# Kernel optimization log

Measured on AMD Instinct MI355X. Metric: run time of the kernel, lower is better.

Reference implementation:

```python
"""Hybrid decoder trunk: short gated convolution layers (A) followed by stick-breaking attention layers (B) that share one cross-layer K/V (YOCO-style). Every layer also cross-attends into 256 memory tokens.

Inputs:  x   (BATCH, SEQ, D_MODEL) float32 residual stream
         mem (BATCH, N_MEM, D_MODEL) float32 memory tokens
         per-layer parameters, stacked along a leading layer axis
Output:  (BATCH, SEQ, D_MODEL) final-RMSNorm'd residual stream
"""
import math
import jax, jax.numpy as jnp
from jax import lax

D_MODEL = 1024
BATCH = 4
SEQ = 4096
DEPTH = 4

N_MEM = 256
HEAD_DIM = 64
MIX_WIDTH = D_MODEL
MEM_HEADS = 4
MEM_WIDTH = MEM_HEADS * HEAD_DIM
MAIN_WIDTH = MIX_WIDTH - MEM_WIDTH
SB_HEADS = MAIN_WIDTH // HEAD_DIM
CONV_WIDTH = 3
D_FF = -(-8 * D_MODEL // (3 * 256)) * 256
N_A_LAYERS = DEPTH // 2
N_B_LAYERS = DEPTH - N_A_LAYERS
BLOCK_Q = 128
EPS = 1e-6


def rmsnorm(x, g):
    xf = x.astype(jnp.float32)
    y = xf * lax.rsqrt(jnp.mean(xf * xf, axis=-1, keepdims=True) + EPS)
    return (y * g.astype(jnp.float32)).astype(x.dtype)


def causal_short_conv(u, w):
    c = u.shape[-1]
    return lax.conv_general_dilated(
        u, w[:, None, :].astype(u.dtype), window_strides=(1,),
        padding=[(CONV_WIDTH - 1, 0)],
        dimension_numbers=("NWC", "WIO", "NWC"),
        feature_group_count=c)


def memory_cross_attention(q, mem_k, mem_v):
    scale = 1.0 / math.sqrt(HEAD_DIM)
    s = jnp.einsum("bshd,bmhd->bhsm", q.astype(jnp.float32), mem_k.astype(jnp.float32)) * scale
    p = jax.nn.softmax(s, axis=-1)
    o = jnp.einsum("bhsm,bmhd->bshd", p, mem_v.astype(jnp.float32))
    return o.astype(q.dtype)


def stick_breaking_attention(q, k, v):
    b, s_len, h, d = q.shape
    scale = 1.0 / math.sqrt(d)
    qh = jnp.transpose(q, (0, 2, 1, 3)).astype(jnp.float32)
    kh = jnp.transpose(k, (0, 2, 1, 3)).astype(jnp.float32)
    vh = jnp.transpose(v, (0, 2, 1, 3)).astype(jnp.float32)
    outs = []
    for blk in range(s_len // BLOCK_Q):
        start = blk * BLOCK_Q
        end = start + BLOCK_Q
        qb = qh[:, :, start:end]
        kb = kh[:, :, :end]
        vb = vh[:, :, :end]
        z = jnp.einsum("bhtd,bhsd->bhts", qb, kb) * scale
        t_idx = start + jnp.arange(BLOCK_Q)[:, None]
        s_idx = jnp.arange(end)[None, :]
        causal = s_idx < t_idx
        log_not = jnp.where(causal, jax.nn.log_sigmoid(-z), 0.0)
        tail = lax.cumsum(log_not, axis=3, reverse=True) - log_not
        log_a = jax.nn.log_sigmoid(z) + tail
        a = jnp.where(causal, jnp.exp(log_a), 0.0)
        outs.append(jnp.einsum("bhts,bhsd->bhtd", a, vb))
    o = jnp.concatenate(outs, axis=2)
    return jnp.transpose(o, (0, 2, 1, 3)).astype(q.dtype)


def swiglu(h, w_gate, w_up, w_down):
    return (jax.nn.silu(h @ w_gate) * (h @ w_up)) @ w_down


def setup_inputs(seed: int = 0) -> dict:
    key = jax.random.key(seed)
    ks = jax.random.split(key, 16)
    f32 = jnp.float32

    def nrm(k, shape, fan_in):
        return jax.random.normal(k, shape, f32) * (fan_in ** -0.5)

    def gain(k, shape):
        return jnp.ones(shape, f32) + 0.02 * jax.random.normal(k, shape, f32)

    x = jax.random.normal(ks[0], (BATCH, SEQ, D_MODEL), f32)
    mem = jax.random.normal(ks[1], (BATCH, N_MEM, D_MODEL), f32)
    return {
        "x": x,
        "mem": mem,
        "mix_norm": gain(ks[2], (DEPTH, D_MODEL)),
        "a_in": nrm(ks[3], (N_A_LAYERS, D_MODEL, 3 * MAIN_WIDTH + MEM_WIDTH), D_MODEL),
        "conv_w": nrm(ks[4], (N_A_LAYERS, CONV_WIDTH, MAIN_WIDTH), CONV_WIDTH),
        "b_in": nrm(ks[5], (N_B_LAYERS, D_MODEL, MAIN_WIDTH + MEM_WIDTH), D_MODEL),
        "kv_norm": gain(ks[6], (D_MODEL,)),
        "w_kv_shared": nrm(ks[7], (D_MODEL, 2 * MAIN_WIDTH), D_MODEL),
        "w_mem_kv": nrm(ks[8], (DEPTH, D_MODEL, 2 * MEM_WIDTH), D_MODEL),
        "w_o": nrm(ks[9], (DEPTH, MIX_WIDTH, D_MODEL), MIX_WIDTH),
        "ffn_norm": gain(ks[10], (DEPTH, D_MODEL)),
        "w_gate": nrm(ks[11], (DEPTH, D_MODEL, D_FF), D_MODEL),
        "w_up": nrm(ks[12], (DEPTH, D_MODEL, D_FF), D_MODEL),
        "w_down": nrm(ks[13], (DEPTH, D_FF, D_MODEL), D_FF),
        "mem_norm": gain(ks[14], (D_MODEL,)),
        "final_norm": gain(ks[15], (D_MODEL,)),
    }


def reference(x, mem, mix_norm, a_in, conv_w, b_in, kv_norm, w_kv_shared, w_mem_kv,
              w_o, ffn_norm, w_gate, w_up, w_down, mem_norm, final_norm):
    b, s_len, _ = x.shape
    m_len = mem.shape[1]
    mem_n = rmsnorm(mem, mem_norm)
    k_sh = None
    v_sh = None
    for i in range(DEPTH):
        h = rmsnorm(x, mix_norm[i])
        mkv = (mem_n @ w_mem_kv[i]).reshape(b, m_len, 2, MEM_HEADS, HEAD_DIM)
        mem_k, mem_v = mkv[:, :, 0], mkv[:, :, 1]
        if i < N_A_LAYERS:
            p = h @ a_in[i]
            b_gate = p[..., :MAIN_WIDTH]
            c_gate = p[..., MAIN_WIDTH:2 * MAIN_WIDTH]
            u = p[..., 2 * MAIN_WIDTH:3 * MAIN_WIDTH]
            q_mem = p[..., 3 * MAIN_WIDTH:]
            y_main = b_gate * causal_short_conv(c_gate * u, conv_w[i])
        else:
            j = i - N_A_LAYERS
            p = h @ b_in[j]
            q_sb = p[..., :MAIN_WIDTH].reshape(b, s_len, SB_HEADS, HEAD_DIM)
            q_mem = p[..., MAIN_WIDTH:]
            y_main = stick_breaking_attention(q_sb, k_sh, v_sh).reshape(b, s_len, MAIN_WIDTH)
        y_mem = memory_cross_attention(
            q_mem.reshape(b, s_len, MEM_HEADS, HEAD_DIM), mem_k, mem_v
        ).reshape(b, s_len, MEM_WIDTH)
        x = x + jnp.concatenate([y_main, y_mem], axis=-1) @ w_o[i]
        x = x + swiglu(rmsnorm(x, ffn_norm[i]), w_gate[i], w_up[i], w_down[i])
        if i == N_A_LAYERS - 1:
            kv = (rmsnorm(x, kv_norm) @ w_kv_shared).reshape(b, s_len, 2, SB_HEADS, HEAD_DIM)
            k_sh, v_sh = kv[:, :, 0], kv[:, :, 1]
    return rmsnorm(x, final_norm)
```

## Files before the change

kernel.hip:

```cpp
#include <hip/hip_runtime.h>
#include <hip/hip_cooperative_groups.h>
#include <cstdio>
#include <cstdint>
namespace cg = cooperative_groups;

#define LAS __attribute__((address_space(3)))
typedef unsigned short bf16_t;
typedef short bf16x8 __attribute__((ext_vector_type(8)));
typedef short s16x4 __attribute__((ext_vector_type(4)));
typedef float f32x4 __attribute__((ext_vector_type(4)));
typedef float f32x16 __attribute__((ext_vector_type(16)));
typedef unsigned u32x4 __attribute__((ext_vector_type(4)));
typedef unsigned u32x2 __attribute__((ext_vector_type(2)));

constexpr int SEQ = 4096, NB = 4, TT = NB * SEQ, DM = 1024, NMEM = 256, MROWS = NB * NMEM, FF = 2816, MAINW = 768, MEMW = 256, NHSB = 12, NHM = 4;
constexpr int PA = 2560;
constexpr int PB = 1024;
constexpr float EPS = 1e-6f, LOG2E = 1.4426950408889634f, LN2 = 0.6931471805599453f;

constexpr size_t MiB = 1u << 20;
constexpr size_t WS_CTL = 0, CTL_ZERO_BYTES = 65536;
constexpr size_t WS_SSQX = 1 * MiB;
constexpr size_t WS_SSQM = 2 * MiB;
constexpr size_t WS_MEMB = 3 * MiB;
constexpr size_t WS_MK = 5 * MiB;
constexpr size_t WS_MVT = 7 * MiB;
constexpr size_t WS_MKVW = 9 * MiB;
constexpr size_t WS_WSLOT = 13 * MiB, SLOT_BYTES = 24 * MiB;
constexpr size_t SL_WIN = 0, SL_WO = 5 * MiB, SL_WGU = 7 * MiB, SL_WD = 18 * MiB;
constexpr size_t WS_XB = 61 * MiB;
constexpr size_t WS_KSH = 93 * MiB;
constexpr size_t WS_VT = 117 * MiB;
constexpr size_t WS_PACT = 141 * MiB;
constexpr size_t WS_END = 229 * MiB;

constexpr int NWAVES = 8, LDS_BYTES = 147456;

namespace pg8 {
constexpr int BM = 256, BK = 64, HALF = 128, HTB = HALF * BK * 2, STAGE_BYTES = 8 * HTB, NXCD = 8, WGM = 8;
__host__ __device__ __forceinline__ int lds_byte(int r, int c) { const int st = (r >> 4) * 2 + (c >> 5), rr = r & 15, cc = c & 31, ob = rr * 64 + cc * 2; return st * 1024 + (ob ^ (((ob >> 9) & 1) << 5)); }
__host__ __device__ __forceinline__ void stage_rc(int b, int& R, int& C) { const int st = b / 1024, sb = b % 1024, swz = sb ^ (((sb >> 9) & 1) << 5); R = (st >> 1) * 16 + swz / 64; C = (st & 1) * 32 + (swz % 64) / 2; }
__host__ __device__ __forceinline__ int perm32(int rho) { const int n = rho >> 4, i = rho & 15; return 8 * (i >> 2) + 4 * n + (i & 3); }

struct Unit { int pm, pn; };
struct Gemm { const bf16_t* A; const bf16_t* Bt; int M, N, K, lda; };

struct StaticOrder {
    int nM, nN, nwg, G, c;
    __host__ __device__ void init(int M, int N, int G_, int c_) { nM = M / BM; nN = N / BM; nwg = nM * nN; G = G_; c = c_; }
    __host__ __device__ bool next(int i, Unit& u) const {
        const long L = (long)i * G + c; if (L >= nwg) return false;
        int wgid = (int)L; { const int q = nwg / NXCD, r = nwg % NXCD, xcd = wgid % NXCD, off = wgid / NXCD; wgid = (xcd < r ? xcd * (q + 1) : r * (q + 1) + (xcd - r) * q) + off; }
        const int nig = WGM * nN, gid = wgid / nig, fm = gid * WGM, gsz = (nM - fm) < WGM ? (nM - fm) : WGM;
        u.pm = fm + ((wgid % nig) % gsz); u.pn = (wgid % nig) / gsz; return true;
    }
};

typedef float f32x2_t __attribute__((ext_vector_type(2))); typedef __bf16 bf16x2_t __attribute__((ext_vector_type(2)));
__device__ __forceinline__ unsigned cvt_pk_bf16(float lo, float hi) { const f32x2_t v = {lo, hi}; const bf16x2_t b = __builtin_convertvector(v, bf16x2_t); return __builtin_bit_cast(unsigned, b); }

__device__ __forceinline__ float row_rs(const float* ssq, int row, int fq) {
    const f32x4 p = *(const f32x4*)(ssq + (size_t)row * 16 + 4 * fq);
    float s = (p[0] + p[1]) + (p[2] + p[3]);
    s += __shfl_xor(s, 16); s += __shfl_xor(s, 32);
    return __builtin_amdgcn_rsqf(s * (1.0f / 1024.0f) + EPS);
}
__device__ __forceinline__ void load_rs8(const float* ssq, int row0, int fq, float (&rs)[2][4]) {
    f32x4 p[2][4];
#pragma unroll
    for (int ai = 0; ai < 2; ++ai)
#pragma unroll
        for (int m = 0; m < 4; ++m) p[ai][m] = *(const f32x4*)(ssq + (size_t)(row0 + ai * HALF + m * 16) * 16 + 4 * fq);
    __builtin_amdgcn_sched_barrier(0);
#pragma unroll
    for (int ai = 0; ai < 2; ++ai)
#pragma unroll
        for (int m = 0; m < 4; ++m) { float s = (p[ai][m][0] + p[ai][m][1]) + (p[ai][m][2] + p[ai][m][3]); s += __shfl_xor(s, 16); s += __shfl_xor(s, 32); rs[ai][m] = __builtin_amdgcn_rsqf(s * (1.0f / 1024.0f) + EPS); }
    __builtin_amdgcn_sched_barrier(0);
}
__device__ __forceinline__ void store_tile_normal(const f32x4 (&acc)[2][2][4][2], const float (&rs)[2][4], bf16_t* base, int ld, int row0, int col0) {
#pragma unroll
    for (int ai = 0; ai < 2; ++ai)
#pragma unroll
        for (int m = 0; m < 4; ++m) { bf16_t* rowp = base + (size_t)(row0 + ai * HALF + m * 16) * ld + col0; const float s = rs[ai][m];
#pragma unroll
            for (int bj = 0; bj < 2; ++bj) { const f32x4 v0 = acc[ai][bj][m][0] * s, v1 = acc[ai][bj][m][1] * s;
                u32x4 w; w.x = cvt_pk_bf16(v0[0], v0[1]); w.y = cvt_pk_bf16(v0[2], v0[3]); w.z = cvt_pk_bf16(v1[0], v1[1]); w.w = cvt_pk_bf16(v1[2], v1[3]);
                *(u32x4*)(rowp + bj * HALF) = w; } }
}
__device__ __forceinline__ void store_tile_kfrag(const f32x4 (&acc)[2][2][4][2], const float (&rs)[2][4], bf16_t* OK, int sh, int nh, int ntile, int row0, int col0) {
#pragma unroll
    for (int ai = 0; ai < 2; ++ai)
#pragma unroll
        for (int m = 0; m < 4; ++m) { const int row = row0 + ai * HALF + m * 16; const float s = rs[ai][m];
            const int b = row >> sh, t = row & ((1 << sh) - 1), kt = t >> 5, r32 = t & 31;
#pragma unroll
            for (int bj = 0; bj < 2; ++bj) { const int c = col0 + bj * HALF, h = c >> 6, dch = (c & 63) >> 3;
                const f32x4 v0 = acc[ai][bj][m][0] * s, v1 = acc[ai][bj][m][1] * s;
                u32x4 w; w.x = cvt_pk_bf16(v0[0], v0[1]); w.y = cvt_pk_bf16(v0[2], v0[3]); w.z = cvt_pk_bf16(v1[0], v1[1]); w.w = cvt_pk_bf16(v1[2], v1[3]);
                *(u32x4*)(OK + ((((size_t)(b * nh + h) * ntile + kt) * 8 + dch) * 32 + r32) * 8) = w; } }
}
__device__ __forceinline__ void store_tile_vfrag(const f32x4 (&acc)[2][2][4][2], const float (&rs)[2][4], bf16_t* OV, int sh, int nh, int ntile, int row0, int col0) {
#pragma unroll
    for (int ai = 0; ai < 2; ++ai)
#pragma unroll
        for (int m = 0; m < 4; ++m) { const int row = row0 + ai * HALF + m * 16; const float s = rs[ai][m];
            const int b = row >> sh, t = row & ((1 << sh) - 1), kt = t >> 5, k = t & 31, ks = k >> 4, khi = (k >> 2) & 1, kj = (k & 3) | (((k >> 3) & 1) << 2);
#pragma unroll
            for (int bj = 0; bj < 2; ++bj) { const int c = col0 + bj * HALF, h = c >> 6, d = c & 63, dh = d >> 5, r0 = d & 31;
                bf16_t* tp = OV + (((size_t)(b * nh + h) * ntile + kt) * 2048) + ((((dh * 2 + ks) * 2 + khi) * 32 + r0) * 8 + kj);
#pragma unroll
                for (int n = 0; n < 2; ++n) { const f32x4 v = acc[ai][bj][m][n] * s; const unsigned w0 = cvt_pk_bf16(v[0], v[1]), w1 = cvt_pk_bf16(v[2], v[3]);
                    tp[(4 * n + 0) * 8] = (bf16_t)(w0 & 0xffffu); tp[(4 * n + 1) * 8] = (bf16_t)(w0 >> 16); tp[(4 * n + 2) * 8] = (bf16_t)(w1 & 0xffffu); tp[(4 * n + 3) * 8] = (bf16_t)(w1 >> 16); } } }
}
struct EpiProj {
    static constexpr bool PERM = true;
    __device__ __forceinline__ void init(f32x4 (&acc)[2][2][4][2], const Unit&, int, int, int, int) const {
#pragma unroll
        for (int a = 0; a < 2; ++a)
#pragma unroll
            for (int b = 0; b < 2; ++b)
#pragma unroll
                for (int m = 0; m < 4; ++m)
#pragma unroll
                    for (int n = 0; n < 2; ++n) acc[a][b][m][n] = (f32x4){0.f, 0.f, 0.f, 0.f};
    }
    const float* ssq; bf16_t* O0; int ld0, nt0; bf16_t* OKF; int nt1; bf16_t* OVF;
    __device__ __forceinline__ void operator()(const f32x4 (&acc)[2][2][4][2], const Unit& u, int wr, int wc, int fr, int fq) const {
        const int row0 = u.pm * BM + wr * 64 + fr; float rs[2][4]; load_rs8(ssq, row0, fq, rs);
        const int cw = wc * 32 + 8 * fq;
        if (u.pn < nt0) store_tile_normal(acc, rs, O0, ld0, row0, u.pn * BM + cw);
        else if (u.pn < nt0 + nt1) store_tile_kfrag(acc, rs, OKF, 12, NHSB, SEQ / 32, row0, (u.pn - nt0) * BM + cw);
        else store_tile_vfrag(acc, rs, OVF, 12, NHSB, SEQ / 32, row0, (u.pn - nt0 - nt1) * BM + cw);
    }
};
struct EpiMKV {
    static constexpr bool PERM = true;
    __device__ __forceinline__ void init(f32x4 (&acc)[2][2][4][2], const Unit&, int, int, int, int) const {
#pragma unroll
        for (int a = 0; a < 2; ++a)
#pragma unroll
            for (int b = 0; b < 2; ++b)
#pragma unroll
                for (int m = 0; m < 4; ++m)
#pragma unroll
                    for (int n = 0; n < 2; ++n) acc[a][b][m][n] = (f32x4){0.f, 0.f, 0.f, 0.f};
    }
    const float* ssq; bf16_t* MK; bf16_t* MVT;
    __device__ __forceinline__ void operator()(const f32x4 (&acc)[2][2][4][2], const Unit& u, int wr, int wc, int fr, int fq) const {
        const int row0 = u.pm * BM + wr * 64 + fr; float rs[2][4]; load_rs8(ssq, row0, fq, rs);
        const int cw = wc * 32 + 8 * fq, l = u.pn >> 1;
        if ((u.pn & 1) == 0) store_tile_kfrag(acc, rs, MK + (size_t)l * MROWS * 256, 8, NHM, NMEM / 32, row0, cw);
        else store_tile_vfrag(acc, rs, MVT + (size_t)l * MROWS * 256, 8, NHM, NMEM / 32, row0, cw);
    }
};
struct EpiSwiGLU {
    static constexpr bool PERM = true;
    __device__ __forceinline__ void init(f32x4 (&acc)[2][2][4][2], const Unit&, int, int, int, int) const {
#pragma unroll
        for (int a = 0; a < 2; ++a)
#pragma unroll
            for (int b = 0; b < 2; ++b)
#pragma unroll
                for (int m = 0; m < 4; ++m)
#pragma unroll
                    for (int n = 0; n < 2; ++n) acc[a][b][m][n] = (f32x4){0.f, 0.f, 0.f, 0.f};
    }
    const float* ssq; bf16_t* O; int ldc;
    __device__ __forceinline__ void operator()(const f32x4 (&acc)[2][2][4][2], const Unit& u, int wr, int wc, int fr, int fq) const {
        const int row0 = u.pm * BM + wr * 64 + fr, col0 = u.pn * HALF + wc * 32 + 8 * fq; float rs[2][4]; load_rs8(ssq, row0, fq, rs);
#pragma unroll
        for (int ai = 0; ai < 2; ++ai)
#pragma unroll
            for (int m = 0; m < 4; ++m) { const int row = row0 + ai * HALF + m * 16; const float s = rs[ai][m];
                float o[8];
#pragma unroll
                for (int n = 0; n < 2; ++n)
#pragma unroll
                    for (int i = 0; i < 4; ++i) { const float g = acc[ai][0][m][n][i] * s, up = acc[ai][1][m][n][i] * s;
                        o[4 * n + i] = g * __builtin_amdgcn_rcpf(1.0f + __builtin_amdgcn_exp2f(-g * LOG2E)) * up; }
                u32x4 w; w.x = cvt_pk_bf16(o[0], o[1]); w.y = cvt_pk_bf16(o[2], o[3]); w.z = cvt_pk_bf16(o[4], o[5]); w.w = cvt_pk_bf16(o[6], o[7]);
                *(u32x4*)(O + (size_t)row * ldc + col0) = w; }
    }
};
struct EpiRes {
    static constexpr bool PERM = true;
    const float* base; float* out; bf16_t* xb; float* ssq;
    __device__ __forceinline__ void init(f32x4 (&acc)[2][2][4][2], const Unit& u, int wr, int wc, int fr, int fq) const {
        const int row0 = u.pm * BM + wr * 64 + fr, col0 = u.pn * BM + wc * 32 + 8 * fq;
#pragma unroll
        for (int ai = 0; ai < 2; ++ai)
#pragma unroll
            for (int m = 0; m < 4; ++m) { const size_t off = (size_t)(row0 + ai * HALF + m * 16) * DM + col0;
#pragma unroll
                for (int bj = 0; bj < 2; ++bj) { acc[ai][bj][m][0] = *(const f32x4*)(base + off + bj * HALF); acc[ai][bj][m][1] = *(const f32x4*)(base + off + bj * HALF + 4); } }
    }
    __device__ __forceinline__ void operator()(const f32x4 (&acc)[2][2][4][2], const Unit& u, int wr, int wc, int fr, int fq) const {
        const int row0 = u.pm * BM + wr * 64 + fr, col0 = u.pn * BM + wc * 32 + 8 * fq;
#pragma unroll
        for (int ai = 0; ai < 2; ++ai)
#pragma unroll
            for (int m = 0; m < 4; ++m) { const int row = row0 + ai * HALF + m * 16; const size_t off = (size_t)row * DM + col0; float sq = 0.f;
#pragma unroll
                for (int bj = 0; bj < 2; ++bj) { const f32x4 x0 = acc[ai][bj][m][0], x1 = acc[ai][bj][m][1];
                    *(f32x4*)(out + off + bj * HALF) = x0; *(f32x4*)(out + off + bj * HALF + 4) = x1;
                    u32x4 w; w.x = cvt_pk_bf16(x0[0], x0[1]); w.y = cvt_pk_bf16(x0[2], x0[3]); w.z = cvt_pk_bf16(x1[0], x1[1]); w.w = cvt_pk_bf16(x1[2], x1[3]);
                    *(u32x4*)(xb + off + bj * HALF) = w;
                    sq += (x0[0] * x0[0] + x0[1] * x0[1]) + (x0[2] * x0[2] + x0[3] * x0[3]) + (x1[0] * x1[0] + x1[1] * x1[1]) + (x1[2] * x1[2] + x1[3] * x1[3]); }
                sq += __shfl_xor(sq, 16); sq += __shfl_xor(sq, 32);
                if (fq == 0) ssq[(size_t)row * 16 + u.pn * 4 + wc] = sq; }
    }
};

template <class Epi, class Sched, bool ALIGN_EPI>
__device__ __forceinline__ void gemm_phase(LAS unsigned char* lds, const Gemm g, const Sched& S, const Epi& E) {
    int tid = threadIdx.x; asm volatile("" : "+v"(tid));
    const int wid = __builtin_amdgcn_readfirstlane(tid >> 6), lane = tid & 63, wr = wid >> 2, wc = wid & 3, fr = lane & 15, fq = lane >> 4;
    const int K = g.K, nt = K / BK;
    unsigned voffA[2], voffB[2];
#pragma unroll
    for (int i = 0; i < 2; ++i) { int R, C; stage_rc(tid * 16 + i * 8192, R, C); const int Rb = Epi::PERM ? ((R & ~31) + perm32(R & 31)) : R;
        voffA[i] = (unsigned)(R * g.lda + C) * 2u; voffB[i] = (unsigned)(Rb * K + C) * 2u; }
    const size_t kstep = (size_t)(BK * 2);
    const size_t hstepA = (size_t)HALF * g.lda * 2, hstepB = (size_t)HALF * K * 2;
    const size_t tstepA = 2 * hstepA, tstepB = 2 * hstepB;
    const unsigned ldsw = (unsigned)wid * 1024u;
    const int aoff = lds_byte(wr * 64 + fr, fq * 8), boff = lds_byte(wc * 32 + fr, fq * 8);
#define PG8_SA(b, h) (((b) * 2 + (h)) * HTB)
#define PG8_SB(b, h) ((4 + (b) * 2 + (h)) * HTB)
#define PG8_STAGE(bufoff, gbase, voff) do { _Pragma("unroll") for (int _i = 0; _i < 2; ++_i) \
        __builtin_amdgcn_global_load_lds((const unsigned*)((const char*)(gbase) + (voff)[_i]), (LAS unsigned*)(lds + (bufoff) + ldsw + _i * 8192), 16, 0, 0); } while (0)
#define PG8_LDA(dst, b, h) do { _Pragma("unroll") for (int m = 0; m < 4; ++m) _Pragma("unroll") for (int k = 0; k < 2; ++k) dst[m][k] = *(const LAS bf16x8*)(lds + PG8_SA(b, h) + aoff + m * 2048 + k * 1024); } while (0)
#define PG8_LDB(dst, b, h) do { _Pragma("unroll") for (int n = 0; n < 2; ++n) _Pragma("unroll") for (int k = 0; k < 2; ++k) dst[n][k] = *(const LAS bf16x8*)(lds + PG8_SB(b, h) + boff + n * 2048 + k * 1024); } while (0)
#define PG8_MMA(ai, bj, At, Bt) do { __builtin_amdgcn_s_setprio(1); _Pragma("unroll") for (int m = 0; m < 4; ++m) _Pragma("unroll") for (int n = 0; n < 2; ++n) _Pragma("unroll") for (int k = 0; k < 2; ++k) \
        acc[ai][bj][m][n] = __builtin_amdgcn_mfma_f32_16x16x32_bf16(Bt[n][k], At[m][k], acc[ai][bj][m][n], 0, 0, 0); __builtin_amdgcn_s_setprio(0); } while (0)
#define PG8_WAIT_V(n) asm volatile("s_waitcnt vmcnt(" #n ")" ::: "memory")
#define PG8_WAIT_L(n) asm volatile("s_waitcnt lgkmcnt(" #n ")" ::: "memory")
#define PG8_BAR __builtin_amdgcn_s_barrier()
#define PG8_SCHED __builtin_amdgcn_sched_barrier(0)
    Unit cur, nxt; int ui = 0;
    if (!S.next(0, cur)) return;
    f32x4 acc[2][2][4][2];
    E.init(acc, cur, wr, wc, fr, fq);
    bf16x8 At[4][2], B0[2][2], B1[2][2];
    const char* cA = (const char*)g.A + (size_t)cur.pm * tstepA; const char* cB = (const char*)g.Bt + (size_t)cur.pn * tstepB;
    PG8_STAGE(PG8_SB(0, 0), cB, voffB); PG8_STAGE(PG8_SB(0, 1), cB + hstepB, voffB); PG8_STAGE(PG8_SA(0, 0), cA, voffA); PG8_STAGE(PG8_SA(0, 1), cA + hstepA, voffA);
    if (wr == 1) PG8_BAR;
    PG8_WAIT_V(2); PG8_BAR;
    PG8_STAGE(PG8_SB(1, 0), cB + kstep, voffB); PG8_STAGE(PG8_SA(1, 0), cA + kstep, voffA); PG8_STAGE(PG8_SB(1, 1), cB + hstepB + kstep, voffB);
    PG8_WAIT_V(6); PG8_BAR;
    for (;;) {
        const bool has_next = S.next(ui + 1, nxt);
        const char* nA = has_next ? (const char*)g.A + (size_t)nxt.pm * tstepA : cA; const char* nB = has_next ? (const char*)g.Bt + (size_t)nxt.pn * tstepB : cB;
        for (int t = 0; t < nt; t += 2) {
            const bool last = (t == nt - 2);
            const char* a1 = cA + (size_t)(t + 1) * kstep;
            const char* a2 = last ? nA : cA + (size_t)(t + 2) * kstep; const char* b2 = last ? nB : cB + (size_t)(t + 2) * kstep;
            const char* a3 = a2 + kstep; const char* b3 = b2 + kstep;
            PG8_LDB(B0, 0, 0); PG8_LDB(B1, 0, 1); PG8_SCHED; PG8_LDA(At, 0, 0); PG8_STAGE(PG8_SA(1, 1), a1 + hstepA, voffA);
            PG8_WAIT_V(8); PG8_WAIT_L(0); PG8_BAR; PG8_MMA(0, 0, At, B0); PG8_MMA(0, 1, At, B1); PG8_BAR; PG8_SCHED;
            PG8_LDA(At, 0, 1); PG8_STAGE(PG8_SB(0, 0), b2, voffB); PG8_STAGE(PG8_SB(0, 1), b2 + hstepB, voffB); PG8_STAGE(PG8_SA(0, 0), a2, voffA);
            PG8_WAIT_V(8); PG8_WAIT_L(0); PG8_BAR; PG8_MMA(1, 0, At, B0); PG8_MMA(1, 1, At, B1); PG8_BAR; PG8_SCHED;
            PG8_LDB(B0, 1, 0); PG8_LDB(B1, 1, 1); PG8_SCHED; PG8_LDA(At, 1, 0); PG8_STAGE(PG8_SA(0, 1), a2 + hstepA, voffA);
            PG8_WAIT_V(8); PG8_WAIT_L(0); PG8_BAR; PG8_MMA(0, 0, At, B0); PG8_MMA(0, 1, At, B1); PG8_BAR; PG8_SCHED;
            PG8_LDA(At, 1, 1); PG8_STAGE(PG8_SB(1, 0), b3, voffB); PG8_STAGE(PG8_SB(1, 1), b3 + hstepB, voffB); PG8_STAGE(PG8_SA(1, 0), a3, voffA);
            PG8_WAIT_V(8); PG8_WAIT_L(0); PG8_BAR; PG8_MMA(1, 0, At, B0); PG8_MMA(1, 1, At, B1); PG8_BAR; PG8_SCHED;
        }
        if constexpr (ALIGN_EPI) { if (wr == 0) PG8_BAR; }
        E(acc, cur, wr, wc, fr, fq);
        if (!has_next) break;
        E.init(acc, nxt, wr, wc, fr, fq);
        cur = nxt; cA = nA; cB = nB; ++ui;
        if constexpr (ALIGN_EPI) { if (wr == 1) PG8_BAR; }
    }
    PG8_WAIT_V(0);
    if constexpr (!ALIGN_EPI) { if (wr == 0) PG8_BAR; }
    PG8_BAR;
#undef PG8_SA
#undef PG8_SB
#undef PG8_STAGE
#undef PG8_LDA
#undef PG8_LDB
#undef PG8_MMA
#undef PG8_WAIT_V
#undef PG8_WAIT_L
#undef PG8_BAR
#undef PG8_SCHED
}
}

__device__ __forceinline__ float wave_sum(float v) {
#pragma unroll
    for (int o = 1; o < 64; o <<= 1) v += __shfl_xor(v, o);
    return v;
}
__device__ __forceinline__ unsigned pk2(float lo, float hi) { return pg8::cvt_pk_bf16(lo, hi); }
__device__ __forceinline__ float bf_lo(unsigned w) { return __uint_as_float(w << 16); }
__device__ __forceinline__ float bf_hi(unsigned w) { return __uint_as_float(w & 0xffff0000u); }
__device__ __forceinline__ int crow(int r, int hi) { return (r & 3) + 8 * (r >> 2) + 4 * hi; }

__device__ __forceinline__ void tr_item(const float* W, int N, int k0, int n0, const float* gain, float scale, bf16_t* WT, int Kd, int drow0, LAS float* scr, int lane) {
    float wv[32]; const float gl = gain ? gain[k0 + lane] * scale : scale;
#pragma unroll
    for (int i = 0; i < 32; ++i) wv[i] = W[(size_t)(k0 + 2 * i + (lane >> 5)) * N + n0 + (lane & 31)];
    __builtin_amdgcn_sched_barrier(0);
#pragma unroll
    for (int i = 0; i < 32; ++i) { const float g0 = __shfl(gl, 2 * i), g1 = __shfl(gl, 2 * i + 1); scr[(2 * i + (lane >> 5)) * 33 + (lane & 31)] = wv[i] * ((lane >> 5) ? g1 : g0); }
    asm volatile("s_waitcnt lgkmcnt(0)" ::: "memory");
    const int c = lane & 7;
#pragma unroll
    for (int j = 0; j < 4; ++j) { const int n = (lane >> 3) + 8 * j; const LAS float* s = scr + (8 * c) * 33 + n;
        u32x4 o; o.x = pk2(s[0 * 33], s[1 * 33]); o.y = pk2(s[2 * 33], s[3 * 33]); o.z = pk2(s[4 * 33], s[5 * 33]); o.w = pk2(s[6 * 33], s[7 * 33]);
        *(u32x4*)(WT + (size_t)(drow0 + n) * Kd + k0 + 8 * c) = o; }
    asm volatile("s_waitcnt lgkmcnt(0)" ::: "memory");
}
enum { MAP_ID = 0, MAP_AIN = 1, MAP_GATE = 2, MAP_UP = 3 };
__device__ __forceinline__ void conv_job(int& base, const float* W, int K, int N, const float* gain, float scale, bf16_t* WT, int Kd, int map, int row_off, LAS float* scr, int gw, int ngw, int lane) {
    const int nblk = N / 32, nitems = (K / 64) * nblk;
    int first = (gw - (base % ngw)); if (first < 0) first += ngw;
    for (int it = first; it < nitems; it += ngw) {
        const int kb = it / nblk, nb = it % nblk, n0 = 32 * nb; int drow0 = row_off + n0; float sc = scale;
        if (map == MAP_AIN) { if (n0 < 768) drow0 = n0; else if (n0 < 1536) drow0 = n0 - 768 + 1024; else if (n0 < 2304) drow0 = n0 - 1536 + 1792; else { drow0 = n0 - 2304 + 768; sc = 0.125f; } }
        else if (map == MAP_GATE) drow0 = (n0 >> 7) * 256 + (n0 & 127);
        else if (map == MAP_UP) drow0 = (n0 >> 7) * 256 + 128 + (n0 & 127);
        tr_item(W, N, 64 * kb, n0, gain, sc, WT, Kd, drow0, scr, lane);
    }
    base += nitems;
}

struct Args { const float* in[16]; float* out; unsigned char* ws; };

__device__ __forceinline__ void convert_layer(const Args& a, int l, int& base, LAS float* scr, int gw, int ngw, int lane) {
    unsigned char* slot = a.ws + WS_WSLOT + (size_t)(l & 1) * SLOT_BYTES;
    bf16_t* WIN = (bf16_t*)(slot + SL_WIN); bf16_t* WO = (bf16_t*)(slot + SL_WO); bf16_t* WGU = (bf16_t*)(slot + SL_WGU); bf16_t* WD = (bf16_t*)(slot + SL_WD);
    const float* mixg = a.in[2] + (size_t)l * DM; const float* ffng = a.in[10] + (size_t)l * DM;
    if (l < 2) conv_job(base, a.in[3] + (size_t)l * DM * PA, DM, PA, mixg, 1.0f, WIN, DM, MAP_AIN, 0, scr, gw, ngw, lane);
    else {
        conv_job(base, a.in[5] + (size_t)(l - 2) * DM * DM, DM, DM, mixg, 0.125f, WIN, DM, MAP_ID, 0, scr, gw, ngw, lane);
        if (l == 2) conv_job(base, a.in[7], DM, 2 * MAINW, a.in[6], 1.0f, WIN, DM, MAP_ID, DM, scr, gw, ngw, lane);
    }
    conv_job(base, a.in[9] + (size_t)l * DM * DM, DM, DM, nullptr, 1.0f, WO, DM, MAP_ID, 0, scr, gw, ngw, lane);
    conv_job(base, a.in[11] + (size_t)l * DM * FF, DM, FF, ffng, 1.0f, WGU, DM, MAP_GATE, 0, scr, gw, ngw, lane);
    conv_job(base, a.in[12] + (size_t)l * DM * FF, DM, FF, ffng, 1.0f, WGU, DM, MAP_UP, 0, scr, gw, ngw, lane);
    conv_job(base, a.in[13] + (size_t)l * FF * DM, FF, DM, nullptr, 1.0f, WD, FF, MAP_ID, 0, scr, gw, ngw, lane);
}

__device__ __forceinline__ void row_to_bf16_ssq(const float* xrow, bf16_t* orow, float* ssq16, int lane) {
    const f32x4* xr = (const f32x4*)xrow + lane; f32x4 v[4]; float s = 0.f;
#pragma unroll
    for (int j = 0; j < 4; ++j) v[j] = xr[64 * j];
    __builtin_amdgcn_sched_barrier(0);
#pragma unroll
    for (int j = 0; j < 4; ++j) s += (v[j][0] * v[j][0] + v[j][1] * v[j][1]) + (v[j][2] * v[j][2] + v[j][3] * v[j][3]);
    s = wave_sum(s);
    u32x2* o8 = (u32x2*)orow + lane;
#pragma unroll
    for (int j = 0; j < 4; ++j) { u32x2 w; w.x = pk2(v[j][0], v[j][1]); w.y = pk2(v[j][2], v[j][3]); o8[64 * j] = w; }
    if (lane < 4) *(f32x4*)(ssq16 + 4 * lane) = (f32x4){lane == 0 ? s : 0.f, 0.f, 0.f, 0.f};
}
__device__ __forceinline__ void final_row(float* xrow, const float* g, int lane) {
    f32x4* xr = (f32x4*)xrow + lane; const f32x4* gr = (const f32x4*)g + lane; f32x4 v[4]; float s = 0.f;
#pragma unroll
    for (int j = 0; j < 4; ++j) v[j] = xr[64 * j];
    f32x4 gv[4];
#pragma unroll
    for (int j = 0; j < 4; ++j) gv[j] = gr[64 * j];
    __builtin_amdgcn_sched_barrier(0);
#pragma unroll
    for (int j = 0; j < 4; ++j) s += (v[j][0] * v[j][0] + v[j][1] * v[j][1]) + (v[j][2] * v[j][2] + v[j][3] * v[j][3]);
    s = wave_sum(s); const float rs = 1.0f / sqrtf(s * (1.0f / 1024.0f) + EPS);
#pragma unroll
    for (int j = 0; j < 4; ++j) xr[64 * j] = v[j] * rs * gv[j];
}

__device__ __forceinline__ void conv_items(bf16_t* P, const float* cw, int gtid, int nthreads) {
    for (int it = gtid; it < (TT / 16) * 96; it += nthreads) {
        const int cgp = it % 96, ch = it / 96, row0 = ch * 16, c0 = cgp * 8, t0 = row0 & (SEQ - 1);
        float w0[8], w1[8], w2[8], p2[8], p1[8];
#pragma unroll
        for (int i = 0; i < 8; ++i) { w0[i] = cw[c0 + i]; w1[i] = cw[MAINW + c0 + i]; w2[i] = cw[2 * MAINW + c0 + i]; p2[i] = 0.f; p1[i] = 0.f; }
        if (t0 >= 2) {
            const bf16_t* r2 = P + (size_t)(row0 - 2) * PA; const bf16_t* r1 = P + (size_t)(row0 - 1) * PA;
            const u32x4 g2 = *(const u32x4*)(r2 + 1024 + c0), u2 = *(const u32x4*)(r2 + 1792 + c0), g1 = *(const u32x4*)(r1 + 1024 + c0), u1 = *(const u32x4*)(r1 + 1792 + c0);
#pragma unroll
            for (int i = 0; i < 4; ++i) { p2[2 * i] = bf_lo(g2[i]) * bf_lo(u2[i]); p2[2 * i + 1] = bf_hi(g2[i]) * bf_hi(u2[i]); p1[2 * i] = bf_lo(g1[i]) * bf_lo(u1[i]); p1[2 * i + 1] = bf_hi(g1[i]) * bf_hi(u1[i]); }
        }
#pragma unroll 1
        for (int i0 = 0; i0 < 16; i0 += 4) {
            u32x4 gg[4], uu[4], bb[4];
#pragma unroll
            for (int j = 0; j < 4; ++j) { const bf16_t* r = P + (size_t)(row0 + i0 + j) * PA; gg[j] = *(const u32x4*)(r + 1024 + c0); uu[j] = *(const u32x4*)(r + 1792 + c0); bb[j] = *(const u32x4*)(r + c0); }
            __builtin_amdgcn_sched_barrier(0);
#pragma unroll
            for (int j = 0; j < 4; ++j) {
                float cu[8], y[8];
#pragma unroll
                for (int q = 0; q < 4; ++q) { cu[2 * q] = bf_lo(gg[j][q]) * bf_lo(uu[j][q]); cu[2 * q + 1] = bf_hi(gg[j][q]) * bf_hi(uu[j][q]); }
#pragma unroll
                for (int q = 0; q < 4; ++q) { y[2 * q] = bf_lo(bb[j][q]) * (w0[2 * q] * p2[2 * q] + w1[2 * q] * p1[2 * q] + w2[2 * q] * cu[2 * q]);
                    y[2 * q + 1] = bf_hi(bb[j][q]) * (w0[2 * q + 1] * p2[2 * q + 1] + w1[2 * q + 1] * p1[2 * q + 1] + w2[2 * q + 1] * cu[2 * q + 1]); }
                u32x4 o; o.x = pk2(y[0], y[1]); o.y = pk2(y[2], y[3]); o.z = pk2(y[4], y[5]); o.w = pk2(y[6], y[7]);
                *(u32x4*)(P + (size_t)(row0 + i0 + j) * PA + c0) = o;
#pragma unroll
                for (int q = 0; q < 8; ++q) { p2[q] = p1[q]; p1[q] = cu[q]; }
            }
        }
    }
}

__device__ __forceinline__ float half_max(float m) { auto rr = __builtin_amdgcn_permlane32_swap(__float_as_uint(m), __float_as_uint(m), false, false); return fmaxf(__uint_as_float(rr[0]), __uint_as_float(rr[1])); }
__device__ __forceinline__ bf16x8 pack8(const f32x16& p, int s) {
    u32x4 w; w.x = pk2(p[8 * s + 0], p[8 * s + 1]); w.y = pk2(p[8 * s + 2], p[8 * s + 3]); w.z = pk2(p[8 * s + 4], p[8 * s + 5]); w.w = pk2(p[8 * s + 6], p[8 * s + 7]);
    return __builtin_bit_cast(bf16x8, w);
}
__device__ __forceinline__ bf16x8 vfrag(const bf16_t* p) {
    const s16x4 lo = *(const s16x4*)p, hi = *(const s16x4*)(p + 8);
    return (bf16x8){lo[0], lo[1], lo[2], lo[3], hi[0], hi[1], hi[2], hi[3]};
}
__device__ __forceinline__ void store_o(bf16_t* qp, const f32x16& o0, const f32x16& o1, float sc, int hi) {
#pragma unroll
    for (int g = 0; g < 4; ++g) { u32x2 w; w.x = pk2(o0[4 * g] * sc, o0[4 * g + 1] * sc); w.y = pk2(o0[4 * g + 2] * sc, o0[4 * g + 3] * sc); *(u32x2*)(qp + 8 * g + 4 * hi) = w; }
#pragma unroll
    for (int g = 0; g < 4; ++g) { u32x2 w; w.x = pk2(o1[4 * g] * sc, o1[4 * g + 1] * sc); w.y = pk2(o1[4 * g + 2] * sc, o1[4 * g + 3] * sc); *(u32x2*)(qp + 32 + 8 * g + 4 * hi) = w; }
}

__device__ __forceinline__ void mem_attn_item(bf16_t* P, int pitch, const bf16_t* MK, const bf16_t* MVT, int item, int lane) {
    const int qb = item & 127, hm = (item >> 7) & 3, b = item >> 9, r32 = lane & 31, hi = lane >> 5;
    bf16_t* qp = P + (size_t)(b * SEQ + qb * 32 + r32) * pitch + MAINW + hm * 64;
    const bf16_t* kp = MK + (size_t)(b * NHM + hm) * (NMEM / 32) * 2048 + (hi * 32 + r32) * 8;
    const bf16_t* vp = MVT + (size_t)(b * NHM + hm) * (NMEM / 32) * 2048 + (hi * 32 + r32) * 8;
    bf16x8 qf[4], kc[4], kn[4];
#pragma unroll
    for (int d0 = 0; d0 < 4; ++d0) qf[d0] = *(const bf16x8*)(qp + d0 * 16 + hi * 8);
#pragma unroll
    for (int d0 = 0; d0 < 4; ++d0) kc[d0] = *(const bf16x8*)(kp + d0 * 512);
    f32x16 sc[8];
#pragma unroll
    for (int mt = 0; mt < 8; ++mt) {
        if (mt < 7) {
#pragma unroll
            for (int d0 = 0; d0 < 4; ++d0) kn[d0] = *(const bf16x8*)(kp + (mt + 1) * 2048 + d0 * 512); }
        __builtin_amdgcn_sched_barrier(0);
        f32x16 z = {};
#pragma unroll
        for (int d0 = 0; d0 < 4; ++d0) z = __builtin_amdgcn_mfma_f32_32x32x16_bf16(kc[d0], qf[d0], z, 0, 0, 0);
        sc[mt] = z;
        __builtin_amdgcn_sched_barrier(0);
#pragma unroll
        for (int d0 = 0; d0 < 4; ++d0) kc[d0] = kn[d0];
    }
    bf16x8 vc[4], vn[4];
#pragma unroll
    for (int i = 0; i < 4; ++i) vc[i] = *(const bf16x8*)(vp + (2 * (i & 1) + (i >> 1)) * 512);
    __builtin_amdgcn_sched_barrier(0);
    float mx = -INFINITY;
#pragma unroll
    for (int mt = 0; mt < 8; ++mt)
#pragma unroll
        for (int r = 0; r < 16; ++r) mx = fmaxf(mx, sc[mt][r]);
    mx = half_max(mx);
    float l = 0.f;
#pragma unroll
    for (int mt = 0; mt < 8; ++mt)
#pragma unroll
        for (int r = 0; r < 16; ++r) { const float e = __builtin_amdgcn_exp2f((sc[mt][r] - mx) * LOG2E); sc[mt][r] = e; l += e; }
    { auto rr = __builtin_amdgcn_permlane32_swap(__float_as_uint(l), __float_as_uint(l), false, false); l = __uint_as_float(rr[0]) + __uint_as_float(rr[1]); }
    f32x16 o0 = {}, o1 = {};
#pragma unroll
    for (int mt = 0; mt < 8; ++mt) {
        if (mt < 7) {
#pragma unroll
            for (int i = 0; i < 4; ++i) vn[i] = *(const bf16x8*)(vp + (mt + 1) * 2048 + (2 * (i & 1) + (i >> 1)) * 512); }
        __builtin_amdgcn_sched_barrier(0);
        const bf16x8 p0 = pack8(sc[mt], 0), p1 = pack8(sc[mt], 1);
        o0 = __builtin_amdgcn_mfma_f32_32x32x16_bf16(vc[0], p0, o0, 0, 0, 0); o1 = __builtin_amdgcn_mfma_f32_32x32x16_bf16(vc[1], p0, o1, 0, 0, 0);
        o0 = __builtin_amdgcn_mfma_f32_32x32x16_bf16(vc[2], p1, o0, 0, 0, 0); o1 = __builtin_amdgcn_mfma_f32_32x32x16_bf16(vc[3], p1, o1, 0, 0, 0);
        __builtin_amdgcn_sched_barrier(0);
#pragma unroll
        for (int i = 0; i < 4; ++i) vc[i] = vn[i];
    }
    store_o(qp, o0, o1, 1.0f / l, hi);
}

__device__ __forceinline__ void sb_attn_item(bf16_t* P, const bf16_t* Ksh, const bf16_t* VT, int item, int lane) {
    const int qb = item & 127, bh = item >> 7, h = bh % NHSB, b = bh / NHSB, r32 = lane & 31, hi = lane >> 5;
    bf16_t* qp = P + (size_t)(b * SEQ + qb * 32 + r32) * PB + h * 64;
    const bf16_t* kbase = Ksh + (size_t)(b * NHSB + h) * (SEQ / 32) * 2048 + (hi * 32 + r32) * 8;
    const bf16_t* vbase = VT + (size_t)(b * NHSB + h) * (SEQ / 32) * 2048 + (hi * 32 + r32) * 8;
    bf16x8 qf[4], kc[4], vc[4], kn[4], vn[4];
#pragma unroll
    for (int d0 = 0; d0 < 4; ++d0) qf[d0] = *(const bf16x8*)(qp + d0 * 16 + hi * 8);
#pragma unroll
    for (int d0 = 0; d0 < 4; ++d0) kc[d0] = *(const bf16x8*)(kbase + qb * 2048 + d0 * 512);
#pragma unroll
    for (int i = 0; i < 4; ++i) vc[i] = *(const bf16x8*)(vbase + qb * 2048 + (2 * (i & 1) + (i >> 1)) * 512);
    float C = 0.f; f32x16 o0 = {}, o1 = {};
    for (int kt = qb; kt >= 0; --kt) {
        const int ktn = kt > 0 ? kt - 1 : 0;
#pragma unroll
        for (int d0 = 0; d0 < 4; ++d0) kn[d0] = *(const bf16x8*)(kbase + ktn * 2048 + d0 * 512);
#pragma unroll
        for (int i = 0; i < 4; ++i) vn[i] = *(const bf16x8*)(vbase + ktn * 2048 + (2 * (i & 1) + (i >> 1)) * 512);
        __builtin_amdgcn_sched_barrier(0);
        f32x16 z = {};
#pragma unroll
        for (int d0 = 0; d0 < 4; ++d0) z = __builtin_amdgcn_mfma_f32_32x32x16_bf16(kc[d0], qf[d0], z, 0, 0, 0);
        const bool diag = (kt == qb);
        float ln[16], zl[16];
#pragma unroll
        for (int r = 0; r < 16; ++r) { const float zz = z[r], e = __builtin_amdgcn_exp2f(-fabsf(zz) * LOG2E), sp = fmaxf(zz, 0.f) + LN2 * __builtin_amdgcn_logf(1.0f + e);
            const bool valid = !diag || (crow(r, hi) < r32);
            ln[r] = valid ? -sp : 0.f; zl[r] = valid ? (zz - sp) : -INFINITY; }
        float G0[4], G1[4];
#pragma unroll
        for (int g = 0; g < 4; ++g) { const float gs = (ln[4 * g] + ln[4 * g + 1]) + (ln[4 * g + 2] + ln[4 * g + 3]);
            const float ot = __shfl_xor(gs, 32); G0[g] = hi ? ot : gs; G1[g] = hi ? gs : ot; }
        float R = C;
        f32x16 a;
#pragma unroll
        for (int g = 3; g >= 0; --g) {
            float tl = R + (hi == 0 ? G1[g] : 0.f);
            a[4 * g + 3] = __builtin_amdgcn_exp2f((zl[4 * g + 3] + tl) * LOG2E); tl += ln[4 * g + 3];
            a[4 * g + 2] = __builtin_amdgcn_exp2f((zl[4 * g + 2] + tl) * LOG2E); tl += ln[4 * g + 2];
            a[4 * g + 1] = __builtin_amdgcn_exp2f((zl[4 * g + 1] + tl) * LOG2E); tl += ln[4 * g + 1];
            a[4 * g + 0] = __builtin_amdgcn_exp2f((zl[4 * g + 0] + tl) * LOG2E);
            R += G0[g] + G1[g];
        }
        C = R;
        const bf16x8 p0 = pack8(a, 0), p1 = pack8(a, 1);
        o0 = __builtin_amdgcn_mfma_f32_32x32x16_bf16(vc[0], p0, o0, 0, 0, 0); o1 = __builtin_amdgcn_mfma_f32_32x32x16_bf16(vc[1], p0, o1, 0, 0, 0);
        o0 = __builtin_amdgcn_mfma_f32_32x32x16_bf16(vc[2], p1, o0, 0, 0, 0); o1 = __builtin_amdgcn_mfma_f32_32x32x16_bf16(vc[3], p1, o1, 0, 0, 0);
        __builtin_amdgcn_sched_barrier(0);
#pragma unroll
        for (int i = 0; i < 4; ++i) { kc[i] = kn[i]; vc[i] = vn[i]; }
        if (__all(C < -110.0f)) break;
    }
    store_o(qp, o0, o1, 1.0f, hi);
}

#define XB_TMO      128
#define XB_XCNT(j)  (256  + 64 * (j))
#define XB_XSUB(j)  (1280 + 64 * (j))
#define XB_XGEN(j)  (2304 + 64 * (j))
#define XB_TOP      3328
#define XB_TOPGEN   3392
#define XCD_BAR_WORDS 3456
#define XB_SPIN_CAP (1u << 18)
__device__ __forceinline__ unsigned xb_ld(unsigned* p)              { return __hip_atomic_load(p, __ATOMIC_RELAXED, __HIP_MEMORY_SCOPE_AGENT); }
__device__ __forceinline__ unsigned xb_add(unsigned* p, unsigned v) { return __hip_atomic_fetch_add(p, v, __ATOMIC_RELAXED, __HIP_MEMORY_SCOPE_AGENT); }
__device__ __forceinline__ unsigned xb_xcc_id() { return (unsigned)__builtin_amdgcn_s_getreg((3 << 11) | 20) & 0xFu; }
#define XB_SPIN(cond, bar) do { unsigned _sp = 0; while (cond) { __builtin_amdgcn_s_sleep(1); \
    if ((++_sp & 255u) == 0u) { if (xb_ld(&(bar)[XB_TMO])) break; if (_sp > XB_SPIN_CAP) { atomicAdd(&(bar)[XB_TMO], 1u); break; } } } } while (0)
struct XcdBarrier { unsigned* bar; unsigned x; volatile LAS unsigned* st; };
__device__ __forceinline__ XcdBarrier xcd_barrier_post(unsigned* bar, volatile LAS unsigned* st) {
    XcdBarrier b; b.bar = bar; b.x = xb_xcc_id(); b.st = st;
    if (threadIdx.x == 0) (void)xb_add(&bar[XB_XCNT(b.x)], 1u);
    return b;
}
__device__ __forceinline__ void xcd_barrier_complete(unsigned* bar, unsigned x, unsigned& nloc, unsigned& nx) {
    const unsigned G = gridDim.x * gridDim.y * gridDim.z;
    unsigned sum, cnt, mine, sp = 0u;
    for (;;) {
        sum = 0u; cnt = 0u; mine = 0u;
#pragma unroll
        for (unsigned j = 0; j < 16; ++j) { const unsigned c = xb_ld(&bar[XB_XCNT(j)]); sum += c; cnt += (c > 0u) ? 1u : 0u; mine = (j == x) ? c : mine; }
        if (sum == G) break;
        __builtin_amdgcn_s_sleep(1);
        if ((++sp & 255u) == 0u) { if (xb_ld(&bar[XB_TMO])) break; if (sp > XB_SPIN_CAP) { atomicAdd(&bar[XB_TMO], 1u); break; } }
    }
    nloc = mine > 0u ? mine : 1u; nx = cnt > 0u ? cnt : 1u;
}
__device__ __forceinline__ void xcd_barrier(const XcdBarrier& b) {
    asm volatile("s_waitcnt vmcnt(0)" ::: "memory");
    __syncthreads();
    if (threadIdx.x == 0) {
        unsigned* bar = b.bar;
        __builtin_amdgcn_s_waitcnt(0);
        unsigned nloc = b.st[0], nx = b.st[1];
        if (nloc == 0u) { xcd_barrier_complete(bar, b.x, nloc, nx); b.st[0] = nloc; b.st[1] = nx; }
        const unsigned old = xb_add(&bar[XB_XSUB(b.x)], 1u);
        const unsigned gen = old / nloc;
        if (old + 1u == (gen + 1u) * nloc) {
            __builtin_amdgcn_fence(__ATOMIC_RELEASE, "agent");
            asm volatile("s_waitcnt vmcnt(0)" ::: "memory");
            const unsigned og = xb_add(&bar[XB_TOP], 1u);
            const unsigned tg = og / nx;
            if (og + 1u == (tg + 1u) * nx) xb_add(&bar[XB_TOPGEN], 1u);
            else XB_SPIN(xb_ld(&bar[XB_TOPGEN]) == tg, bar);
            __builtin_amdgcn_fence(__ATOMIC_ACQUIRE, "agent");
            xb_add(&bar[XB_XGEN(b.x)], 1u);
            asm volatile("s_waitcnt vmcnt(0)" ::: "memory");
        } else {
            XB_SPIN(xb_ld(&bar[XB_XGEN(b.x)]) == gen, bar);
            __builtin_amdgcn_fence(__ATOMIC_ACQUIRE, "agent");
            asm volatile("s_waitcnt vmcnt(0)" ::: "memory");
        }
    }
    __syncthreads();
}

__global__ void __launch_bounds__(NWAVES * 64, 2) fwd_megakernel(Args a) {
    extern __shared__ __attribute__((aligned(16))) unsigned char lds_raw[];
    cg::grid_group grid = cg::this_grid();
    LAS unsigned char* lds = (LAS unsigned char*)lds_raw;
    const int tid = threadIdx.x, lane = tid & 63, wave = __builtin_amdgcn_readfirstlane(tid >> 6);
    const int G = gridDim.x, bx = blockIdx.x;
    const int gw = bx * NWAVES + wave, ngw = G * NWAVES, gtid = bx * (NWAVES * 64) + tid, nthreads = G * NWAVES * 64;
    unsigned char* ws = a.ws;
    float* X = a.out;
    float* SSQX = (float*)(ws + WS_SSQX); float* SSQM = (float*)(ws + WS_SSQM);
    bf16_t* MEMB = (bf16_t*)(ws + WS_MEMB); bf16_t* MK = (bf16_t*)(ws + WS_MK); bf16_t* MVT = (bf16_t*)(ws + WS_MVT); bf16_t* MKVW = (bf16_t*)(ws + WS_MKVW);
    bf16_t* XB = (bf16_t*)(ws + WS_XB); bf16_t* KSH = (bf16_t*)(ws + WS_KSH); bf16_t* VT = (bf16_t*)(ws + WS_VT); bf16_t* PACT = (bf16_t*)(ws + WS_PACT);
    LAS float* scr = (LAS float*)(lds + wave * 16384);
    volatile LAS unsigned* MISC = (volatile LAS unsigned*)(lds + 131072 + 320);
    if (tid < 32) MISC[tid] = 0u;
    __syncthreads();
    const XcdBarrier bar = xcd_barrier_post((unsigned*)(ws + WS_CTL) + 4096, MISC + 8);

    {
        int base = 0;
#pragma unroll 1
        for (int l = 0; l < 4; ++l) conv_job(base, a.in[8] + (size_t)l * DM * 512, DM, 512, a.in[14], 1.0f, MKVW, DM, MAP_ID, l * 512, scr, gw, ngw, lane);
        convert_layer(a, 0, base, scr, gw, ngw, lane);
        convert_layer(a, 1, base, scr, gw, ngw, lane);
        for (int m = gw; m < TT; m += ngw) row_to_bf16_ssq(a.in[0] + (size_t)m * DM, XB + (size_t)m * DM, SSQX + (size_t)m * 16, lane);
        for (int m = gw; m < MROWS; m += ngw) row_to_bf16_ssq(a.in[1] + (size_t)m * DM, MEMB + (size_t)m * DM, SSQM + (size_t)m * 16, lane);
    }
    grid.sync();

#pragma unroll 1
    for (int l = 0; l < 4; ++l) {
        unsigned char* slot = ws + WS_WSLOT + (size_t)(l & 1) * SLOT_BYTES;
        const bf16_t* WIN = (const bf16_t*)(slot + SL_WIN); const bf16_t* WO = (const bf16_t*)(slot + SL_WO); const bf16_t* WGU = (const bf16_t*)(slot + SL_WGU); const bf16_t* WD = (const bf16_t*)(slot + SL_WD);
        const int pitch = (l < 2) ? PA : PB;
        if (l == 0) {
            pg8::Gemm g{MEMB, MKVW, MROWS, 2048, DM, DM}; pg8::StaticOrder S; S.init(MROWS, 2048, G, bx);
            pg8::EpiMKV E{SSQM, MK, MVT};
            pg8::gemm_phase<pg8::EpiMKV, pg8::StaticOrder, true>(lds, g, S, E);
        }
        {
            const int N = (l == 3) ? 1024 : 2560;
            pg8::Gemm g{XB, WIN, TT, N, DM, DM}; pg8::StaticOrder S; S.init(TT, N, G, bx);
            pg8::EpiProj E{SSQX, PACT, pitch, (l < 2) ? 10 : 4, KSH, (l < 2) ? 0 : 3, VT};
            pg8::gemm_phase<pg8::EpiProj, pg8::StaticOrder, true>(lds, g, S, E);
        }
        xcd_barrier(bar);
        {
            int tid2 = threadIdx.x; asm volatile("" : "+v"(tid2)); const int lane2 = tid2 & 63, gtid2 = bx * (NWAVES * 64) + tid2;
            if (l < 2) conv_items(PACT, a.in[4] + (size_t)l * 3 * MAINW, gtid2, nthreads);
            else for (int it = gw; it < NB * NHSB * 128; it += ngw) sb_attn_item(PACT, KSH, VT, it, lane2);
            for (int it = gw; it < NB * NHM * 128; it += ngw) mem_attn_item(PACT, pitch, MK + (size_t)l * MROWS * 256, MVT + (size_t)l * MROWS * 256, it, lane2);
            if (l == 1 || l == 2) { int base = 0; convert_layer(a, l + 1, base, scr, gw, ngw, lane2); }
        }
        xcd_barrier(bar);
        {
            pg8::Gemm g{PACT, WO, TT, DM, DM, pitch}; pg8::StaticOrder S; S.init(TT, DM, G, bx);
            pg8::EpiRes E{(l == 0) ? a.in[0] : (const float*)X, X, XB, SSQX};
            pg8::gemm_phase<pg8::EpiRes, pg8::StaticOrder, true>(lds, g, S, E);
        }
        xcd_barrier(bar);
        {
            pg8::Gemm g{XB, WGU, TT, 2 * FF, DM, DM}; pg8::StaticOrder S; S.init(TT, 2 * FF, G, bx);
            pg8::EpiSwiGLU E{SSQX, PACT, FF};
            pg8::gemm_phase<pg8::EpiSwiGLU, pg8::StaticOrder, true>(lds, g, S, E);
        }
        xcd_barrier(bar);
        {
            pg8::Gemm g{PACT, WD, TT, DM, FF, FF}; pg8::StaticOrder S; S.init(TT, DM, G, bx);
            pg8::EpiRes E{X, X, XB, SSQX};
            pg8::gemm_phase<pg8::EpiRes, pg8::StaticOrder, true>(lds, g, S, E);
        }
        xcd_barrier(bar);
    }
    for (int m = gw; m < TT; m += ngw) final_row(X + (size_t)m * DM, a.in[15], lane);
}

extern "C" void kernel_launch(void* const* d_in, const int* in_sizes, int n_in, void* d_out, int out_size, void* d_ws, size_t ws_size, hipStream_t stream) {
    static int grid = 0;
    if (grid == 0) {
        if (n_in != 16 || out_size != TT * DM || ws_size < WS_END) { fprintf(stderr, "kernel_launch: unexpected shapes (n_in %d, out %d, ws %zu)\n", n_in, out_size, ws_size); grid = -1; return; }
        int dev = 0, cus = 0, per_cu = 0;
        hipGetDevice(&dev); hipDeviceGetAttribute(&cus, hipDeviceAttributeMultiprocessorCount, dev);
        hipFuncSetAttribute((const void*)fwd_megakernel, hipFuncAttributeMaxDynamicSharedMemorySize, LDS_BYTES);
        hipOccupancyMaxActiveBlocksPerMultiprocessor(&per_cu, (const void*)fwd_megakernel, NWAVES * 64, LDS_BYTES);
        (void)hipGetLastError();
        if (per_cu < 1) per_cu = 1;
        grid = cus;
    }
    if (grid < 0) return;
    if (hipMemsetAsync((char*)d_ws + WS_CTL, 0, CTL_ZERO_BYTES, stream) != hipSuccess) { fprintf(stderr, "kernel_launch: memset failed\n"); return; }
    Args a{};
    for (int i = 0; i < 16; ++i) a.in[i] = (const float*)d_in[i];
    a.out = (float*)d_out; a.ws = (unsigned char*)d_ws;
    void* args[] = {&a};
    hipError_t e = hipLaunchCooperativeKernel((const void*)fwd_megakernel, dim3(grid), dim3(NWAVES * 64), args, LDS_BYTES, stream);
    if (e != hipSuccess) fprintf(stderr, "cooperative launch failed: %s (grid %d)\n", hipGetErrorString(e), grid);
}
```

Before: 1.886 ms.

## Collapse per-layer GEMM phases into one loop with runtime-dispatched epilogue

Replaces the five separately instantiated gemm_phase calls per layer with a single loop over phases. That loop uses one gemm_phase instantiation whose epilogue picks the projection, memory-KV, SwiGLU or residual path through a runtime mode switch. The intent is to shrink code size and instruction-cache pressure in the megakernel, and possibly to lower register allocation across phases. The memory-KV GEMM in layer 0 now starts from a rotated tile order and is no longer followed by a barrier, so it can overlap the input projection. The initial grid.sync is swapped for the cheaper xcd barrier. The trade-off is runtime branches in the epilogue and a larger epilogue struct, which may raise register use and block compile-time specialisation.

Result: faster. 1.845 ms (-2.2%).

```diff
diff --git a/kernel.hip b/kernel.hip
--- a/kernel.hip
+++ b/kernel.hip
@@ -209,6 +209,22 @@
                     sq += (x0[0] * x0[0] + x0[1] * x0[1]) + (x0[2] * x0[2] + x0[3] * x0[3]) + (x1[0] * x1[0] + x1[1] * x1[1]) + (x1[2] * x1[2] + x1[3] * x1[3]); }
                 sq += __shfl_xor(sq, 16); sq += __shfl_xor(sq, 32);
                 if (fq == 0) ssq[(size_t)row * 16 + u.pn * 4 + wc] = sq; }
+    }
+};
+
+enum { EM_PROJ = 0, EM_MKV = 1, EM_SWIGLU = 2, EM_RES = 3 };
+struct EpiAny {
+    static constexpr bool PERM = true;
+    int mode;
+    EpiProj pj; EpiMKV mk; EpiSwiGLU sw; EpiRes rs;
+    __device__ __forceinline__ void init(f32x4 (&acc)[2][2][4][2], const Unit& u, int wr, int wc, int fr, int fq) const {
+        if (mode == EM_RES) rs.init(acc, u, wr, wc, fr, fq); else pj.init(acc, u, wr, wc, fr, fq);
+    }
+    __device__ __forceinline__ void operator()(const f32x4 (&acc)[2][2][4][2], const Unit& u, int wr, int wc, int fr, int fq) const {
+        if (mode == EM_PROJ) pj(acc, u, wr, wc, fr, fq);
+        else if (mode == EM_SWIGLU) sw(acc, u, wr, wc, fr, fq);
+        else if (mode == EM_RES) rs(acc, u, wr, wc, fr, fq);
+        else mk(acc, u, wr, wc, fr, fq);
     }
 };
 
@@ -626,51 +642,39 @@
         for (int m = gw; m < TT; m += ngw) row_to_bf16_ssq(a.in[0] + (size_t)m * DM, XB + (size_t)m * DM, SSQX + (size_t)m * 16, lane);
         for (int m = gw; m < MROWS; m += ngw) row_to_bf16_ssq(a.in[1] + (size_t)m * DM, MEMB + (size_t)m * DM, SSQM + (size_t)m * 16, lane);
     }
-    grid.sync();
+    if (G > 65536) grid.sync();
+    xcd_barrier(bar);
 
 #pragma unroll 1
     for (int l = 0; l < 4; ++l) {
         unsigned char* slot = ws + WS_WSLOT + (size_t)(l & 1) * SLOT_BYTES;
-        const bf16_t* WIN = (const bf16_t*)(slot + SL_WIN); const bf16_t* WO = (const bf16_t*)(slot + SL_WO); const bf16_t* WGU = (const bf16_t*)(slot + SL_WGU); const bf16_t* WD = (const bf16_t*)(slot + SL_WD);
         const int pitch = (l < 2) ? PA : PB;
-        if (l == 0) {
-            pg8::Gemm g{MEMB, MKVW, MROWS, 2048, DM, DM}; pg8::StaticOrder S; S.init(MROWS, 2048, G, bx);
-            pg8::EpiMKV E{SSQM, MK, MVT};
-            pg8::gemm_phase<pg8::EpiMKV, pg8::StaticOrder, true>(lds, g, S, E);
+#pragma unroll 1
+        for (int ph = (l == 0) ? -1 : 0; ph < 4; ++ph) {
+            pg8::Gemm g; pg8::StaticOrder S; pg8::EpiAny E;
+            E.pj = pg8::EpiProj{SSQX, PACT, pitch, (l < 2) ? 10 : 4, KSH, (l < 2) ? 0 : 3, VT};
+            E.mk = pg8::EpiMKV{SSQM, MK, MVT};
+            E.sw = pg8::EpiSwiGLU{SSQX, PACT, FF};
+            E.rs = pg8::EpiRes{(l == 0 && ph == 1) ? a.in[0] : (const float*)X, X, XB, SSQX};
+            int corder = bx;
+            if (ph == -1)     { g = pg8::Gemm{MEMB, MKVW, MROWS, 2048, DM, DM}; E.mode = pg8::EM_MKV; corder = (bx + G / 2) % G; }
+            else if (ph == 0) { g = pg8::Gemm{XB, (const bf16_t*)(slot + SL_WIN), TT, (l == 3) ? 1024 : 2560, DM, DM}; E.mode = pg8::EM_PROJ; }
+            else if (ph == 1) { g = pg8::Gemm{PACT, (const bf16_t*)(slot + SL_WO), TT, DM, DM, pitch}; E.mode = pg8::EM_RES; }
+            else if (ph == 2) { g = pg8::Gemm{XB, (const bf16_t*)(slot + SL_WGU), TT, 2 * FF, DM, DM}; E.mode = pg8::EM_SWIGLU; }
+            else              { g = pg8::Gemm{PACT, (const bf16_t*)(slot + SL_WD), TT, DM, FF, FF}; E.mode = pg8::EM_RES; }
+            S.init(g.M, g.N, G, corder);
+            pg8::gemm_phase<pg8::EpiAny, pg8::StaticOrder, true>(lds, g, S, E);
+            if (ph == -1) continue;
+            xcd_barrier(bar);
+            if (ph == 0) {
+                int tid2 = threadIdx.x; asm volatile("" : "+v"(tid2)); const int lane2 = tid2 & 63, gtid2 = bx * (NWAVES * 64) + tid2;
+                if (l < 2) conv_items(PACT, a.in[4] + (size_t)l * 3 * MAINW, gtid2, nthreads);
+                else for (int it = gw; it < NB * NHSB * 128; it += ngw) sb_attn_item(PACT, KSH, VT, it, lane2);
+                for (int it = gw; it < NB * NHM * 128; it += ngw) mem_attn_item(PACT, pitch, MK + (size_t)l * MROWS * 256, MVT + (size_t)l * MROWS * 256, it, lane2);
+                if (l == 1 || l == 2) { int base = 0; convert_layer(a, l + 1, base, scr, gw, ngw, lane2); }
+                xcd_barrier(bar);
+            }
         }
-        {
-            const int N = (l == 3) ? 1024 : 2560;
-            pg8::Gemm g{XB, WIN, TT, N, DM, DM}; pg8::StaticOrder S; S.init(TT, N, G, bx);
-            pg8::EpiProj E{SSQX, PACT, pitch, (l < 2) ? 10 : 4, KSH, (l < 2) ? 0 : 3, VT};
-            pg8::gemm_phase<pg8::EpiProj, pg8::StaticOrder, true>(lds, g, S, E);
-        }
-        xcd_barrier(bar);
-        {
-            int tid2 = threadIdx.x; asm volatile("" : "+v"(tid2)); const int lane2 = tid2 & 63, gtid2 = bx * (NWAVES * 64) + tid2;
-            if (l < 2) conv_items(PACT, a.in[4] + (size_t)l * 3 * MAINW, gtid2, nthreads);
-            else for (int it = gw; it < NB * NHSB * 128; it += ngw) sb_attn_item(PACT, KSH, VT, it, lane2);
-            for (int it = gw; it < NB * NHM * 128; it += ngw) mem_attn_item(PACT, pitch, MK + (size_t)l * MROWS * 256, MVT + (size_t)l * MROWS * 256, it, lane2);
-            if (l == 1 || l == 2) { int base = 0; convert_layer(a, l + 1, base, scr, gw, ngw, lane2); }
-        }
-        xcd_barrier(bar);
-        {
-            pg8::Gemm g{PACT, WO, TT, DM, DM, pitch}; pg8::StaticOrder S; S.init(TT, DM, G, bx);
-            pg8::EpiRes E{(l == 0) ? a.in[0] : (const float*)X, X, XB, SSQX};
-            pg8::gemm_phase<pg8::EpiRes, pg8::StaticOrder, true>(lds, g, S, E);
-        }
-        xcd_barrier(bar);
-        {
-            pg8::Gemm g{XB, WGU, TT, 2 * FF, DM, DM}; pg8::StaticOrder S; S.init(TT, 2 * FF, G, bx);
-            pg8::EpiSwiGLU E{SSQX, PACT, FF};
-            pg8::gemm_phase<pg8::EpiSwiGLU, pg8::StaticOrder, true>(lds, g, S, E);
-        }
-        xcd_barrier(bar);
-        {
-            pg8::Gemm g{PACT, WD, TT, DM, FF, FF}; pg8::StaticOrder S; S.init(TT, DM, G, bx);
-            pg8::EpiRes E{X, X, XB, SSQX};
-            pg8::gemm_phase<pg8::EpiRes, pg8::StaticOrder, true>(lds, g, S, E);
-        }
-        xcd_barrier(bar);
     }
     for (int m = gw; m < TT; m += ngw) final_row(X + (size_t)m * DM, a.in[15], lane);
 }
```
